# Kernel tuning notes

Measured on AMD Instinct MI355X. Metric: run time of the kernel, lower is better.

Reference implementation:

```python
import math
import jax
import jax.numpy as jnp
from jax import lax
import numpy as np

D_MODEL = 1024
BATCH = 4
SEQ = 4096
DEPTH = 2

GRID_W = 64

NA_HEADS = 8
NA_HEAD_DIM = 64
NA_WIN_ROWS = 8
NA_WIN_COLS = 16
NA_QBLOCK = 16
NA_KBLOCK = NA_QBLOCK + NA_WIN_COLS
WIDTH_A = NA_HEADS * NA_HEAD_DIM

GLA_HEADS = 4
GLA_DK = 64
GLA_DV = 128
GLA_RANK = 16
GLA_GATE_NORM = 16.0
WIDTH_B = GLA_HEADS * GLA_DV

HGRN_HEADS = 4
HGRN_DIM = 128
WIDTH_C = HGRN_HEADS * HGRN_DIM

SSD_HEADS = 8
SSD_HEAD_DIM = 64
SSD_GROUPS = 2
SSD_STATE = 128
SSD_CONV = 4
SSD_CHUNK = 64
WIDTH_D = SSD_HEADS * SSD_HEAD_DIM
SSD_CONV_CH = WIDTH_D + 2 * SSD_GROUPS * SSD_STATE
CONV_PAD = (SSD_CONV // 2, (SSD_CONV - 1) // 2)

REC_CHUNK = 16

N_EVEN = (DEPTH + 1) // 2
N_ODD = DEPTH // 2
EVEN_SPLITS = (WIDTH_A, WIDTH_A, WIDTH_A, WIDTH_A, GLA_HEADS * GLA_DK, GLA_HEADS * GLA_DK, WIDTH_B, WIDTH_B, GLA_RANK, GLA_RANK)
ODD_SPLITS = (WIDTH_C, WIDTH_C, WIDTH_C, WIDTH_C, WIDTH_C, WIDTH_D, SSD_CONV_CH, SSD_HEADS, SSD_HEADS)
EVEN_IN = 4 * WIDTH_A + 2 * GLA_HEADS * GLA_DK + 2 * WIDTH_B + 2 * GLA_RANK
ODD_IN = 5 * WIDTH_C + WIDTH_D + SSD_CONV_CH + 2 * SSD_HEADS

DEEPNORM_ALPHA = (2 * DEPTH) ** 0.25
DEEPNORM_BETA = (8 * DEPTH) ** -0.25
LN_EPS = 1e-5
RMS_EPS = 1e-6


def split_cols(t, sizes):
    idx = np.cumsum(np.array(sizes))[:-1].tolist()
    return jnp.split(t, idx, axis=-1)


def layer_norm(x, g, b):
    xf = x.astype(jnp.float32)
    mu = jnp.mean(xf, -1, keepdims=True)
    var = jnp.mean(jnp.square(xf - mu), -1, keepdims=True)
    return ((xf - mu) * lax.rsqrt(var + LN_EPS) * g + b).astype(x.dtype)


def rms_norm(x, g):
    xf = x.astype(jnp.float32)
    return xf * lax.rsqrt(jnp.mean(jnp.square(xf), -1, keepdims=True) + RMS_EPS) * g.astype(jnp.float32)


def neighbourhood_attention(q, k, v, rpb):
    bsz, seq, heads, dh = q.shape
    rows = seq // GRID_W
    kr = min(NA_WIN_ROWS, rows)
    ncb = GRID_W // NA_QBLOCK
    r = jnp.arange(rows)
    row_start = jnp.clip(r - kr // 2, 0, rows - kr)
    key_rows = row_start[:, None] + jnp.arange(kr)[None, :]
    blk_start = jnp.clip(jnp.arange(ncb) * NA_QBLOCK - NA_WIN_COLS // 2, 0, GRID_W - NA_KBLOCK)
    key_cols = blk_start[:, None] + jnp.arange(NA_KBLOCK)[None, :]
    q_cols = (jnp.arange(ncb) * NA_QBLOCK)[:, None] + jnp.arange(NA_QBLOCK)[None, :]
    col_start = jnp.clip(q_cols - NA_WIN_COLS // 2, 0, GRID_W - NA_WIN_COLS)
    kc = key_cols[:, None, :]
    cs = col_start[:, :, None]
    col_ok = (kc >= cs) & (kc < cs + NA_WIN_COLS)
    nk = kr * NA_KBLOCK
    valid = jnp.broadcast_to(col_ok[:, :, None, :], (ncb, NA_QBLOCK, kr, NA_KBLOCK)).reshape(ncb, NA_QBLOCK, nk)
    dr_idx = key_rows - r[:, None] + NA_WIN_ROWS - 1
    dc_idx = jnp.clip(kc - q_cols[:, :, None], 1 - NA_WIN_COLS, NA_WIN_COLS - 1) + NA_WIN_COLS - 1
    bias = rpb[:, dr_idx[:, None, None, :, None], dc_idx[None, :, :, None, :]]
    bias = bias.reshape(heads, rows, ncb, NA_QBLOCK, nk).transpose(1, 2, 0, 3, 4).astype(jnp.float32)
    k_grid = k.reshape(bsz, rows, GRID_W, heads, dh)
    v_grid = v.reshape(bsz, rows, GRID_W, heads, dh)
    g_r = key_rows[:, None, :, None]
    g_c = key_cols[None, :, None, :]
    kg = k_grid[:, g_r, g_c].reshape(bsz, rows, ncb, nk, heads, dh)
    vg = v_grid[:, g_r, g_c].reshape(bsz, rows, ncb, nk, heads, dh)
    qb = q.reshape(bsz, rows, ncb, NA_QBLOCK, heads, dh)
    s = jnp.einsum('brnqhd,brnkhd->brnhqk', qb, kg).astype(jnp.float32) * (dh ** -0.5) + bias[None]
    s = jnp.where(valid[None, None, :, None], s, -jnp.inf)
    p = jax.nn.softmax(s, axis=-1).astype(v.dtype)
    o = jnp.einsum('brnhqk,brnkhd->brnqhd', p, vg)
    return o.reshape(bsz, seq, heads, dh)


def chunked_gated_recurrence(q, k, v, log_f):
    bsz, heads, seq, kd = q.shape
    vd = v.shape[-1]
    n = seq // REC_CHUNK
    q, k, log_f = [t.astype(jnp.float32).reshape(bsz, heads, n, REC_CHUNK, kd) for t in (q, k, log_f)]
    v = v.astype(jnp.float32).reshape(bsz, heads, n, REC_CHUNK, vd)
    b = jnp.cumsum(log_f, axis=3)
    mask = jnp.tril(jnp.ones((REC_CHUNK, REC_CHUNK), dtype=bool))
    diff = b[:, :, :, :, None, :] - b[:, :, :, None, :, :]
    decay_ij = jnp.exp(jnp.where(mask[:, :, None], diff, -jnp.inf))
    attn = jnp.einsum('bhnik,bhnjk,bhnijk->bhnij', q, k, decay_ij)
    o = jnp.einsum('bhnij,bhnjv->bhniv', attn, v)
    b_last = b[:, :, :, -1:, :]
    u = jnp.einsum('bhnjk,bhnjv->bhnkv', k * jnp.exp(b_last - b), v)
    chunk_decay = jnp.exp(b_last[:, :, :, 0, :])

    def step(s, inp):
        d, u_n = inp
        return d[..., None] * s + u_n, s

    s0 = jnp.zeros((bsz, heads, kd, vd), jnp.float32)
    _, s_prev = lax.scan(step, s0, (jnp.moveaxis(chunk_decay, 2, 0), jnp.moveaxis(u, 2, 0)))
    s_prev = jnp.moveaxis(s_prev, 0, 2)
    o = o + jnp.einsum('bhnik,bhnkv->bhniv', q * jnp.exp(b), s_prev)
    return o.reshape(bsz, heads, seq, vd)


def bidir_gated_recurrence(q, v, k_fwd, lf_fwd, k_bwd, lf_bwd):
    rev = lambda t: jnp.flip(t, axis=2)
    fwd = chunked_gated_recurrence(q, k_fwd, v, lf_fwd)
    bwd = rev(chunked_gated_recurrence(rev(q), rev(k_bwd), rev(v), rev(lf_bwd)))
    return fwd + bwd


def ssd_chunked(x, a, bm, cm):
    bsz, seq, heads, hp = x.shape
    groups, ns = bm.shape[2], bm.shape[3]
    rep = heads // groups
    n = seq // SSD_CHUNK
    x = x.astype(jnp.float32).reshape(bsz, n, SSD_CHUNK, groups, rep, hp)
    a = a.astype(jnp.float32).reshape(bsz, n, SSD_CHUNK, groups, rep).transpose(0, 3, 4, 1, 2)
    bm = bm.astype(jnp.float32).reshape(bsz, n, SSD_CHUNK, groups, ns)
    cm = cm.astype(jnp.float32).reshape(bsz, n, SSD_CHUNK, groups, ns)
    a_cum = jnp.cumsum(a, axis=-1)
    mask = jnp.tril(jnp.ones((SSD_CHUNK, SSD_CHUNK), dtype=bool))
    seg = jnp.exp(jnp.where(mask, a_cum[..., :, None] - a_cum[..., None, :], -jnp.inf))
    cb = jnp.einsum('bnigs,bnjgs->bgnij', cm, bm)
    y = jnp.einsum('bgnij,bgrnij,bnjgrp->bnigrp', cb, seg, x)
    decay_states = jnp.exp(a_cum[..., -1:] - a_cum)
    states = jnp.einsum('bnjgs,bgrnj,bnjgrp->bngrps', bm, decay_states, x)
    chunk_decay = jnp.exp(a_cum[..., -1])

    def step(s, inp):
        d, st = inp
        return d[..., None, None] * s + st, s

    s0 = jnp.zeros((bsz, groups, rep, hp, ns), jnp.float32)
    _, s_prev = lax.scan(step, s0, (jnp.moveaxis(chunk_decay, 3, 0), jnp.moveaxis(states, 1, 0)))
    s_prev = jnp.moveaxis(s_prev, 0, 1)
    y = y + jnp.einsum('bnigs,bgrni,bngrps->bnigrp', cm, jnp.exp(a_cum), s_prev)
    return y.reshape(bsz, seq, heads, hp)


def even_mixer(h, w_in, rpb, gla_w_up, gla_b, gla_norm_g, w_out):
    bsz, seq, _ = h.shape
    aq, ak, av, ag, bq, bk, bv, bg, lr_f, lr_b = split_cols(h @ w_in, EVEN_SPLITS)

    def heads(t, nh):
        return t.reshape(bsz, seq, nh, -1)

    def bhld(t, nh):
        return heads(t, nh).transpose(0, 2, 1, 3)

    ya = neighbourhood_attention(heads(aq, NA_HEADS), heads(ak, NA_HEADS), heads(av, NA_HEADS), rpb)
    ya = ya.reshape(bsz, seq, WIDTH_A) * jax.nn.silu(ag)

    def log_gate(lr, d):
        z = (lr @ gla_w_up[d] + gla_b[d]).astype(jnp.float32)
        return bhld(jax.nn.log_sigmoid(z) / GLA_GATE_NORM, GLA_HEADS)

    qb = bhld(bq, GLA_HEADS) * (GLA_DK ** -0.5)
    kb = bhld(bk, GLA_HEADS)
    ob = bidir_gated_recurrence(qb, bhld(bv, GLA_HEADS), kb, log_gate(lr_f, 0), kb, log_gate(lr_b, 1))
    ob = rms_norm(ob, gla_norm_g).transpose(0, 2, 1, 3).reshape(bsz, seq, WIDTH_B)
    yb = ob.astype(h.dtype) * jax.nn.silu(bg)
    return jnp.concatenate([ya, yb], axis=-1) @ w_out


def odd_mixer(h, w_in, lb, hgrn_norm_g, conv_w, conv_b, dt_bias, a_log, d_skip, ssm_norm_g, w_out):
    bsz, seq, _ = h.shape
    cq, cf_f, cf_b, ci, cg, dz, dxbc, dt_f, dt_b = split_cols(h @ w_in, ODD_SPLITS)

    def bhld(t, nh):
        return t.reshape(bsz, seq, nh, -1).transpose(0, 2, 1, 3)

    log_lb = jnp.log(lb)
    log_ub = jnp.log1p(-lb)

    def forget(z):
        z = z.astype(jnp.float32)
        log_f = jnp.logaddexp(log_lb, log_ub + jax.nn.log_sigmoid(z))
        k = (1.0 - lb) * jax.nn.sigmoid(-z)
        return bhld(k, HGRN_HEADS), bhld(log_f, HGRN_HEADS)

    k_f, lf_f = forget(cf_f)
    k_b, lf_b = forget(cf_b)
    qc = bhld(cq, HGRN_HEADS) * (HGRN_DIM ** -0.5)
    oc = bidir_gated_recurrence(qc, bhld(ci, HGRN_HEADS), k_f, lf_f, k_b, lf_b)
    oc = rms_norm(oc, hgrn_norm_g).transpose(0, 2, 1, 3).reshape(bsz, seq, WIDTH_C)
    yc = oc.astype(h.dtype) * jax.nn.silu(cg)

    xbc = lax.conv_general_dilated(dxbc, conv_w[:, None, :], (1,), [CONV_PAD],
                                   dimension_numbers=('NWC', 'WIO', 'NWC'),
                                   feature_group_count=SSD_CONV_CH)
    xbc = jax.nn.silu(xbc + conv_b)
    xs, bm, cm = split_cols(xbc, (WIDTH_D, SSD_GROUPS * SSD_STATE, SSD_GROUPS * SSD_STATE))
    xs = xs.reshape(bsz, seq, SSD_HEADS, SSD_HEAD_DIM).astype(jnp.float32)
    bm = bm.reshape(bsz, seq, SSD_GROUPS, SSD_STATE)
    cm = cm.reshape(bsz, seq, SSD_GROUPS, SSD_STATE)

    def dir_inputs(dt_raw, d):
        dt = jax.nn.softplus(dt_raw.astype(jnp.float32) + dt_bias[d].astype(jnp.float32))
        return xs * dt[..., None], dt * (-jnp.exp(a_log[d].astype(jnp.float32)))

    x_fw, a_fw = dir_inputs(dt_f, 0)
    x_bw, a_bw = dir_inputs(dt_b, 1)
    rev = lambda t: jnp.flip(t, axis=1)
    y = (ssd_chunked(x_fw, a_fw, bm, cm)
         + rev(ssd_chunked(rev(x_bw), rev(a_bw), rev(bm), rev(cm)))
# ... rest of the reference not shown
```

## Files before the change

### kernel.hip

```cpp
#include <hip/hip_runtime.h>
#include <hip/hip_cooperative_groups.h>
#include <cstdio>
namespace cg = cooperative_groups;

typedef unsigned short bf16;
using bf16x8 = __attribute__((ext_vector_type(8))) short;
using f32x4 = __attribute__((ext_vector_type(4))) float;

#define M_TOK 16384
#define DM 1024
#define SEQ 4096
#define EVEN_N 3616
#define EVEN_NP 3712
#define ODD_N 4112
#define ODD_NP 4224
#define ALPHA 1.4142135623730951f

#define WS_MOD 0ull
#define WS_LB (WS_MOD + 98304ull)
#define WS_WEI (WS_LB + 2048ull)
#define WS_WEO (WS_WEI + 3712ull * 2048)
#define WS_WOI (WS_WEO + 1024ull * 2048)
#define WS_WOO (WS_WOI + 4224ull * 2048)
#define WS_H (WS_WOO + 1024ull * 2048)
#define WS_PROJ (WS_H + 16384ull * 2048)
#define WS_O (WS_PROJ + 16384ull * 4112 * 2)
#define WS_ST WS_O
#define WS_DEC (WS_O + 2ull * 16384 * 512 * 4)
#define WS_SSQ (WS_DEC + 2ull * 16 * 64 * 128 * 4)
#define WS_BAR (WS_SSQ + 2ull * 16384 * 4)
#define WS_END (WS_BAR + 16384ull)

struct P {
  const float *x, *c, *ada_w, *ada_b, *ln_g, *ln_b, *e_w_in, *e_rpb, *gla_w_up, *gla_b, *gla_g, *e_w_out;
  const float *o_w_in, *hgrn_lb, *hgrn_g, *conv_w, *conv_b, *dt_bias, *a_log, *d_skip, *ssm_g, *o_w_out;
  float* out;
  unsigned char* ws;
};

__device__ __forceinline__ bf16 f2bf(float f) {
  __bf16 h = (__bf16)f;
  return *(bf16*)&h;
}
using u32x4 = __attribute__((ext_vector_type(4))) unsigned;
__device__ __forceinline__ u32x4 gload16_asm(const void* ptr) {
  u32x4 r;
  asm volatile("global_load_dwordx4 %0, %1, off" : "=v"(r) : "v"(ptr));
  return r;
}
__device__ __forceinline__ float bf2f(bf16 h) { return __uint_as_float(((unsigned)h) << 16); }
__device__ __forceinline__ float silu_f(float v) { return v / (1.f + __expf(-v)); }
__device__ __forceinline__ float sigmoid_f(float v) { return 1.f / (1.f + __expf(-v)); }
__device__ __forceinline__ float log_sigmoid_f(float z) { return fminf(z, 0.f) - __logf(1.f + __expf(-fabsf(z))); }
__device__ __forceinline__ float softplus_f(float z) { return fmaxf(z, 0.f) + log1pf(__expf(-fabsf(z))); }
__device__ __forceinline__ float wave_sum(float v) {
#pragma unroll
  for (int o = 32; o > 0; o >>= 1) v += __shfl_xor(v, o, 64);
  return v;
}

__device__ __forceinline__ void transpose_item(const float* __restrict__ src, int N, bf16* __restrict__ dst, int li, unsigned char* smem) {
  float* tile = (float*)smem;
  const int tid = threadIdx.x;
  const int kt = li & 15, ntile = li >> 4;
#pragma unroll
  for (int i = 0; i < 16; ++i) {
    int row = i * 4 + (tid >> 6), col = tid & 63;
    int n = ntile * 64 + col;
    float v = (n < N) ? src[(size_t)(kt * 64 + row) * N + n] : 0.f;
    tile[row * 65 + col] = v;
  }
  __syncthreads();
#pragma unroll
  for (int i = 0; i < 16; ++i) {
    int r = i * 4 + (tid >> 6), cc = tid & 63;
    dst[(size_t)(ntile * 64 + r) * 1024 + kt * 64 + cc] = f2bf(tile[cc * 65 + r]);
  }
}

__device__ __forceinline__ void mod_item(const P& p, int idx, unsigned char* smem) {
  float* cond = (float*)smem;
  float* red = cond + 4096;
  const int tid = threadIdx.x;
  const int l = idx / 192, nc = idx % 192;
  for (int e = tid; e < 4096; e += 256) cond[e] = silu_f(p.c[e]);
  __syncthreads();
  const int kg = tid >> 4, col = tid & 15, n = nc * 16 + col;
  float a0 = 0.f, a1 = 0.f, a2 = 0.f, a3 = 0.f;
  const float* w = p.ada_w + (size_t)l * 1024 * 3072 + n;
#pragma unroll 16
  for (int k = kg * 64; k < kg * 64 + 64; ++k) {
    float wv = w[(size_t)k * 3072];
    a0 += cond[k] * wv; a1 += cond[1024 + k] * wv; a2 += cond[2048 + k] * wv; a3 += cond[3072 + k] * wv;
  }
  red[(kg * 4 + 0) * 16 + col] = a0; red[(kg * 4 + 1) * 16 + col] = a1;
  red[(kg * 4 + 2) * 16 + col] = a2; red[(kg * 4 + 3) * 16 + col] = a3;
  __syncthreads();
  if (tid < 64) {
    const int b = tid >> 4;
    float sum = 0.f;
#pragma unroll
    for (int q = 0; q < 16; ++q) sum += red[(q * 4 + b) * 16 + col];
    float* mod = (float*)(p.ws + WS_MOD);
    mod[(size_t)(l * 4 + b) * 3072 + n] = sum + p.ada_b[l * 3072 + n];
  }
}

__device__ __forceinline__ void phase_setup(const P& p, unsigned char* smem) {
  const int M0 = 384, T0 = M0 + 16 * 58, T1 = T0 + 256, T2 = T1 + 16 * 66, T3 = T2 + 256, T5 = T3 + 1;
  for (int it = blockIdx.x; it < T5; it += gridDim.x) {
    if (it < M0) mod_item(p, it, smem);
    else if (it < T0) transpose_item(p.e_w_in, EVEN_N, (bf16*)(p.ws + WS_WEI), it - M0, smem);
    else if (it < T1) transpose_item(p.e_w_out, 1024, (bf16*)(p.ws + WS_WEO), it - T0, smem);
    else if (it < T2) transpose_item(p.o_w_in, ODD_N, (bf16*)(p.ws + WS_WOI), it - T1, smem);
    else if (it < T3) transpose_item(p.o_w_out, 1024, (bf16*)(p.ws + WS_WOO), it - T2, smem);
    else {
      float* lbv = (float*)(p.ws + WS_LB);
      for (int j = threadIdx.x; j < 512; j += 256) {
        float a = p.hgrn_lb[j], bb = p.hgrn_lb[512 + j];
        lbv[j] = 1.f / (1.f + __expf(a - bb));
      }
    }
    __syncthreads();
  }
}

__device__ __forceinline__ void phase_h0(const P& p) {
  const float* mod = (const float*)(p.ws + WS_MOD);
  bf16* hb = (bf16*)(p.ws + WS_H);
  const size_t total = (size_t)M_TOK * 128;
  for (size_t i = (size_t)blockIdx.x * 256 + threadIdx.x; i < total; i += (size_t)gridDim.x * 256) {
    int m = (int)(i >> 7), n = (int)(i & 127) * 8, b = m >> 12;
    const float4* xp = (const float4*)(p.x + (size_t)m * 1024 + n);
    const float4* sh = (const float4*)(mod + (size_t)b * 3072 + n);
    const float4* sc = (const float4*)(mod + (size_t)b * 3072 + 1024 + n);
    float4 x0 = xp[0], x1 = xp[1], s0 = sh[0], s1 = sh[1], c0 = sc[0], c1 = sc[1];
    uint4 o;
    o.x = (unsigned)f2bf(x0.x * (1.f + c0.x) + s0.x) | ((unsigned)f2bf(x0.y * (1.f + c0.y) + s0.y) << 16);
    o.y = (unsigned)f2bf(x0.z * (1.f + c0.z) + s0.z) | ((unsigned)f2bf(x0.w * (1.f + c0.w) + s0.w) << 16);
    o.z = (unsigned)f2bf(x1.x * (1.f + c1.x) + s1.x) | ((unsigned)f2bf(x1.y * (1.f + c1.y) + s1.y) << 16);
    o.w = (unsigned)f2bf(x1.z * (1.f + c1.z) + s1.z) | ((unsigned)f2bf(x1.w * (1.f + c1.w) + s1.w) << 16);
    *(uint4*)(hb + (size_t)m * 1024 + n) = o;
  }
}

#define LSTR 64
template <int EPI>
__device__ __forceinline__ void gemm_tile(const bf16* __restrict__ A, const bf16* __restrict__ Bt, int m0, int n0,
                                          unsigned char* smem, bf16* __restrict__ C, int ldc, int nreal,
                                          const float* __restrict__ X, float* __restrict__ R, const float* __restrict__ gate) {
  bf16* As = (bf16*)smem;
  bf16* Bs = As + 2 * 128 * LSTR;
  const int tid = threadIdx.x, lane = tid & 63, wave = tid >> 6;
  const int wm = wave >> 1, wn = wave & 1;
  f32x4 acc[4][4];
#pragma unroll
  for (int i = 0; i < 4; ++i)
#pragma unroll
    for (int j = 0; j < 4; ++j) acc[i][j] = (f32x4){0.f, 0.f, 0.f, 0.f};
  u32x4 ra[3][4], rb[3][4];
  const int lrow = tid >> 3, lkc = tid & 7;
  const int lsw = (lkc ^ (lrow & 7)) * 8;
  const bf16* Ag = A + (size_t)(m0 + lrow) * 1024 + lkc * 8;
  const bf16* Bg = Bt + (size_t)(n0 + lrow) * 1024 + lkc * 8;
#pragma unroll
  for (int t = 0; t < 3; ++t)
#pragma unroll
    for (int i = 0; i < 4; ++i) {
      ra[t][i] = gload16_asm(Ag + (size_t)i * 32 * 1024 + t * 64);
      rb[t][i] = gload16_asm(Bg + (size_t)i * 32 * 1024 + t * 64);
    }
  asm volatile("s_waitcnt vmcnt(16)"
               : "+v"(ra[0][0]), "+v"(ra[0][1]), "+v"(ra[0][2]), "+v"(ra[0][3]), "+v"(rb[0][0]), "+v"(rb[0][1]), "+v"(rb[0][2]), "+v"(rb[0][3])
               :: "memory");
#pragma unroll
  for (int i = 0; i < 4; ++i) {
    *(u32x4*)(As + (lrow + i * 32) * LSTR + lsw) = ra[0][i];
    *(u32x4*)(Bs + (lrow + i * 32) * LSTR + lsw) = rb[0][i];
  }
  __syncthreads();
#pragma unroll
  for (int kt = 0; kt < 16; ++kt) {
    const int buf = kt & 1;
    if (kt + 1 < 16) {
      const int sn = (kt + 1) % 3;
      if (kt + 2 < 16) {
        asm volatile("s_waitcnt vmcnt(8)"
                     : "+v"(ra[sn][0]), "+v"(ra[sn][1]), "+v"(ra[sn][2]), "+v"(ra[sn][3]), "+v"(rb[sn][0]), "+v"(rb[sn][1]), "+v"(rb[sn][2]), "+v"(rb[sn][3])
                     :: "memory");
      } else {
        asm volatile("s_waitcnt vmcnt(0)"
                     : "+v"(ra[sn][0]), "+v"(ra[sn][1]), "+v"(ra[sn][2]), "+v"(ra[sn][3]), "+v"(rb[sn][0]), "+v"(rb[sn][1]), "+v"(rb[sn][2]), "+v"(rb[sn][3])
                     :: "memory");
      }
      bf16* Aw = As + (buf ^ 1) * 128 * LSTR;
      bf16* Bw = Bs + (buf ^ 1) * 128 * LSTR;
#pragma unroll
      for (int i = 0; i < 4; ++i) {
        *(u32x4*)(Aw + (lrow + i * 32) * LSTR + lsw) = ra[sn][i];
        *(u32x4*)(Bw + (lrow + i * 32) * LSTR + lsw) = rb[sn][i];
      }
    }
    if (kt + 3 < 16) {
#pragma unroll
      for (int i = 0; i < 4; ++i) {
        ra[kt % 3][i] = gload16_asm(Ag + (size_t)i * 32 * 1024 + (kt + 3) * 64);
        rb[kt % 3][i] = gload16_asm(Bg + (size_t)i * 32 * 1024 + (kt + 3) * 64);
      }
    }
    const bf16* Ab = As + buf * 128 * LSTR;
    const bf16* Bb = Bs + buf * 128 * LSTR;
#pragma unroll
    for (int s = 0; s < 2; ++s) {
      bf16x8 wf[4], xf[4];
#pragma unroll
      for (int i = 0; i < 4; ++i) {
        wf[i] = *(const bf16x8*)(Bb + (wn * 64 + i * 16 + (lane & 15)) * LSTR + (((s * 4 + (lane >> 4)) ^ (lane & 7)) * 8));
        xf[i] = *(const bf16x8*)(Ab + (wm * 64 + i * 16 + (lane & 15)) * LSTR + (((s * 4 + (lane >> 4)) ^ (lane & 7)) * 8));
      }
#pragma unroll
      for (int i = 0; i < 4; ++i)
#pragma unroll
        for (int j = 0; j < 4; ++j) acc[i][j] = __builtin_amdgcn_mfma_f32_16x16x32_bf16(wf[i], xf[j], acc[i][j], 0, 0, 0);
    }
    __syncthreads();
  }
#pragma unroll
  for (int i = 0; i < 4; ++i) {
    const int n = n0 + wn * 64 + i * 16 + (lane >> 4) * 4;
#pragma unroll
    for (int j = 0; j < 4; ++j) {
      const int m = m0 + wm * 64 + j * 16 + (lane & 15);
      f32x4 a = acc[i][j];
      if (EPI == 0) {
        if (n < nreal) {
          uint2 o;
          o.x = (unsigned)f2bf(a[0]) | ((unsigned)f2bf(a[1]) << 16);
          o.y = (unsigned)f2bf(a[2]) | ((unsigned)f2bf(a[3]) << 16);
          *(uint2*)(C + (size_t)m * ldc + n) = o;
        }
      } else {
        const int b = m >> 12;
        float4 xv = *(const float4*)(X + (size_t)m * 1024 + n);
        float4 g = *(const float4*)(gate + (size_t)b * 3072 + n);
        float4 o;
        o.x = ALPHA * xv.x + g.x * a[0];
        o.y = ALPHA * xv.y + g.y * a[1];
        o.z = ALPHA * xv.z + g.z * a[2];
        o.w = ALPHA * xv.w + g.w * a[3];
        *(float4*)(R + (size_t)m * 1024 + n) = o;
      }
    }
  }
}

template <int EPI>
__device__ __forceinline__ void phase_gemm(const bf16* A, const bf16* Bt, int ntn, unsigned char* smem, bf16* C, int ldc, int nreal,
                           const float* X, float* R, const float* gate) {
  const int total = (M_TOK / 128) * ntn;
  for (int t = blockIdx.x; t < total; t += gridDim.x) {
    int mt = t / ntn, nt = t % ntn;
    gemm_tile<EPI>(A, Bt, mt * 128, nt * 128, smem, C, ldc, nreal, X, R, gate);
  }
}

__device__ __forceinline__ void phase_ln(const P& p, int l, bool write_h) {
  const float* mod = (const float*)(p.ws + WS_MOD);
  bf16* hb = (bf16*)(p.ws + WS_H);
  const int lane = threadIdx.x & 63, wave = threadIdx.x >> 6;
  const float* g = p.ln_g + l * 1024;
  const float* bb = p.ln_b + l * 1024;
  for (int row = blockIdx.x * 4 + wave; row < M_TOK; row += gridDim.x * 4) {
    float* rp = p.out + (size_t)row * 1024;
    float4 v[4];
    float s = 0.f;
#pragma unroll
    for (int q = 0; q < 4; ++q) {
      v[q] = *(const float4*)(rp + (lane + 64 * q) * 4);
      s += v[q].x + v[q].y + v[q].z + v[q].w;
    }
    const float mu = wave_sum(s) * (1.f / 1024.f);
    float s2 = 0.f;
#pragma unroll
    for (int q = 0; q < 4; ++q) {
      float a = v[q].x - mu, b2 = v[q].y - mu, c2 = v[q].z - mu, d2 = v[q].w - mu;
      s2 += a * a + b2 * b2 + c2 * c2 + d2 * d2;
    }
    const float rstd = rsqrtf(wave_sum(s2) * (1.f / 1024.f) + 1e-5f);
    const int b = row >> 12;
#pragma unroll
    for (int q = 0; q < 4; ++q) {
      const int n = (lane + 64 * q) * 4;
      float4 gg = *(const float4*)(g + n), be = *(const float4*)(bb + n);
      float4 o;
      o.x = (v[q].x - mu) * rstd * gg.x + be.x;
      o.y = (v[q].y - mu) * rstd * gg.y + be.y;
      o.z = (v[q].z - mu) * rstd * gg.z + be.z;
      o.w = (v[q].w - mu) * rstd * gg.w + be.w;
      *(float4*)(rp + n) = o;
      if (write_h) {
        const float* md = mod + (size_t)(4 + b) * 3072;
        float4 sh = *(const float4*)(md + n), sc = *(const float4*)(md + 1024 + n);
        uint2 hh;
        hh.x = (unsigned)f2bf(o.x * (1.f + sc.x) + sh.x) | ((unsigned)f2bf(o.y * (1.f + sc.y) + sh.y) << 16);
        hh.y = (unsigned)f2bf(o.z * (1.f + sc.z) + sh.z) | ((unsigned)f2bf(o.w * (1.f + sc.w) + sh.w) << 16);
        *(uint2*)(hb + (size_t)row * 1024 + n) = hh;
      }
    }
  }
}

__device__ __forceinline__ void na_item(const P& p, int item, unsigned char* smem) {
  const int h = item & 7, r = (item >> 3) & 63, b = item >> 9;
  bf16* VT = (bf16*)smem;
  float* RPB = (float*)(VT + 64 * 520);
  const bf16* projb = (const bf16*)(p.ws + WS_PROJ) + (size_t)b * 4096 * EVEN_N;
  bf16* yb = (bf16*)(p.ws + WS_H);
  const int tid = threadIdx.x, lane = tid & 63, n = tid >> 6;
  const int q = lane & 15, g4 = lane >> 4;
  int rs = r - 4; rs = rs < 0 ? 0 : (rs > 56 ? 56 : rs);
#pragma unroll 4
  for (int i = 0; i < 16; ++i) {
    const int pair = i * 256 + tid, key = pair & 511, ch = pair >> 9;
    const int tok = (rs + (key >> 6)) * 64 + (key & 63);
    uint4 u = *(const uint4*)(projb + (size_t)tok * EVEN_N + 1024 + h * 64 + ch * 8);
    bf16* dst = VT + (ch * 8) * 520 + key;
    dst[0 * 520] = (bf16)(u.x & 0xffffu); dst[1 * 520] = (bf16)(u.x >> 16);
    dst[2 * 520] = (bf16)(u.y & 0xffffu); dst[3 * 520] = (bf16)(u.y >> 16);
    dst[4 * 520] = (bf16)(u.z & 0xffffu); dst[5 * 520] = (bf16)(u.z >> 16);
    dst[6 * 520] = (bf16)(u.w & 0xffffu); dst[7 * 520] = (bf16)(u.w >> 16);
  }
  for (int i = tid; i < 465; i += 256) RPB[i] = p.e_rpb[h * 465 + i];
  const int qcol = n * 16 + q;
  const int qtok = r * 64 + qcol;
  const int bs = n == 0 ? 0 : (n == 1 ? 8 : (n == 2 ? 24 : 32));
  const bf16x8 qf0 = *(const bf16x8*)(projb + (size_t)qtok * EVEN_N + h * 64 + g4 * 8);
  const bf16x8 qf1 = *(const bf16x8*)(projb + (size_t)qtok * EVEN_N + h * 64 + 32 + g4 * 8);
  f32x4 st[16];
#pragma unroll
  for (int tt = 0; tt < 16; ++tt) {
    const int ktok = (rs + (tt >> 1)) * 64 + bs + (tt & 1) * 16 + q;
    const bf16* kp = projb + (size_t)ktok * EVEN_N + 512 + h * 64 + g4 * 8;
    bf16x8 kf0 = *(const bf16x8*)kp, kf1 = *(const bf16x8*)(kp + 32);
    f32x4 z = (f32x4){0.f, 0.f, 0.f, 0.f};
    z = __builtin_amdgcn_mfma_f32_16x16x32_bf16(kf0, qf0, z, 0, 0, 0);
    st[tt] = __builtin_amdgcn_mfma_f32_16x16x32_bf16(kf1, qf1, z, 0, 0, 0);
  }
  __syncthreads();
  int cs = qcol - 8; cs = cs < 0 ? 0 : (cs > 48 ? 48 : cs);
  float mx = -1e30f;
#pragma unroll
  for (int tt = 0; tt < 16; ++tt) {
    const float* brow = RPB + (rs + (tt >> 1) - r + 7) * 31;
#pragma unroll
    for (int rr = 0; rr < 4; ++rr) {
      const int kcol = bs + (tt & 1) * 16 + g4 * 4 + rr;
      const bool valid = (kcol >= cs) && (kcol < cs + 16);
      int dc = kcol - qcol + 15; dc = dc < 0 ? 0 : (dc > 30 ? 30 : dc);
      const float sc = valid ? st[tt][rr] * 0.125f + brow[dc] : -1e30f;
      st[tt][rr] = sc;
      mx = fmaxf(mx, sc);
    }
  }
  mx = fmaxf(mx, __shfl_xor(mx, 16, 64));
  mx = fmaxf(mx, __shfl_xor(mx, 32, 64));
  float lsum = 0.f;
#pragma unroll
  for (int tt = 0; tt < 16; ++tt)
#pragma unroll
    for (int rr = 0; rr < 4; ++rr) {
      const float pe = __expf(st[tt][rr] - mx);
      st[tt][rr] = pe;
      lsum += pe;
    }
  lsum += __shfl_xor(lsum, 16, 64);
  lsum += __shfl_xor(lsum, 32, 64);
  f32x4 ot[4];
#pragma unroll
  for (int dt = 0; dt < 4; ++dt) ot[dt] = (f32x4){0.f, 0.f, 0.f, 0.f};
#pragma unroll
  for (int kr = 0; kr < 8; ++kr) {
    uint4 pw;
    pw.x = (unsigned)f2bf(st[2 * kr][0]) | ((unsigned)f2bf(st[2 * kr][1]) << 16);
    pw.y = (unsigned)f2bf(st[2 * kr][2]) | ((unsigned)f2bf(st[2 * kr][3]) << 16);
    pw.z = (unsigned)f2bf(st[2 * kr + 1][0]) | ((unsigned)f2bf(st[2 * kr + 1][1]) << 16);
    pw.w = (unsigned)f2bf(st[2 * kr + 1][2]) | ((unsigned)f2bf(st[2 * kr + 1][3]) << 16);
    const bf16x8 pf = *(bf16x8*)&pw;
#pragma unroll
    for (int dt = 0; dt < 4; ++dt) {
      const bf16* vp = VT + (dt * 16 + q) * 520 + kr * 64 + bs + g4 * 4;
      uint2 lo = *(const uint2*)vp, hi = *(const uint2*)(vp + 16);
      uint4 vw; vw.x = lo.x; vw.y = lo.y; vw.z = hi.x; vw.w = hi.y;
      ot[dt] = __builtin_amdgcn_mfma_f32_16x16x32_bf16(*(bf16x8*)&vw, pf, ot[dt], 0, 0, 0);
    }
  }
  const float inv = 1.f / lsum;
#pragma unroll
  for (int dt = 0; dt < 4; ++dt) {
    const int d0 = dt * 16 + g4 * 4;
    uint2 gu = *(const uint2*)(projb + (size_t)qtok * EVEN_N + 1536 + h * 64 + d0);
    f32x4 y;
    y[0] = ot[dt][0] * inv * silu_f(__uint_as_float(gu.x << 16));
    y[1] = ot[dt][1] * inv * silu_f(__uint_as_float(gu.x & 0xffff0000u));
    y[2] = ot[dt][2] * inv * silu_f(__uint_as_float(gu.y << 16));
    y[3] = ot[dt][3] * inv * silu_f(__uint_as_float(gu.y & 0xffff0000u));
    uint2 o;
    o.x = (unsigned)f2bf(y[0]) | ((unsigned)f2bf(y[1]) << 16);
    o.y = (unsigned)f2bf(y[2]) | ((unsigned)f2bf(y[3]) << 16);
    *(uint2*)(yb + ((size_t)b * 4096 + qtok) * 1024 + h * 64 + d0) = o;
  }
}

template <int K, int MODE>
struct GateC {
  float w[16];
// ... 612 lines not shown
            const bool valid = dir ? (j >= i) : (j <= i);
            const float arg = fminf(aci - ACUM[c * 64 + j], 0.f);
            m[r] = valid ? gt[jt][r] * __expf(arg) * DTV[c * 64 + j] : 0.f;
          }
          *(uint2*)(AI + i * 72 + j0) = pack4(m);
        }
      }
      __syncthreads();
#pragma unroll
      for (int ks = 0; ks < 2; ++ks) {
        bf16x8 xf = *(const bf16x8*)(XT + (wave * 16 + (lane & 15)) * 72 + ks * 32 + (lane >> 4) * 8);
#pragma unroll
        for (int it = 0; it < 4; ++it) {
          bf16x8 af = *(const bf16x8*)(AI + (it * 16 + (lane & 15)) * 72 + ks * 32 + (lane >> 4) * 8);
          o[it] = __builtin_amdgcn_mfma_f32_16x16x32_bf16(xf, af, o[it], 0, 0, 0);
        }
      }
      f32x4 tI[4];
#pragma unroll
      for (int it = 0; it < 4; ++it) tI[it] = (f32x4){0.f, 0.f, 0.f, 0.f};
      asm volatile("s_waitcnt vmcnt(0)" : "+v"(stf[0]), "+v"(stf[1]), "+v"(stf[2]), "+v"(stf[3]) :: "memory");
#pragma unroll
      for (int ks = 0; ks < 4; ++ks) {
        bf16x8 sf = *(bf16x8*)&stf[ks];
#pragma unroll
        for (int it = 0; it < 4; ++it) {
          bf16x8 cf = *(const bf16x8*)(CI + (it * 16 + (lane & 15)) * 136 + ks * 32 + (lane >> 4) * 8);
          tI[it] = __builtin_amdgcn_mfma_f32_16x16x32_bf16(sf, cf, tI[it], 0, 0, 0);
        }
      }
#pragma unroll
      for (int it = 0; it < 4; ++it) {
        const float ea = __expf(ACUM[c * 64 + it * 16 + (lane & 15)]);
#pragma unroll
        for (int r = 0; r < 4; ++r) o[it][r] += ea * tI[it][r];
      }
      __syncthreads();
    }
    {
      const float dsk = p.d_skip[head];
      const int p0 = wave * 16 + (lane >> 4) * 4;
      float4 gg = *(const float4*)(p.ssm_g + head * 64 + p0);
#pragma unroll
      for (int it = 0; it < 4; ++it) {
        const int i = it * 16 + (lane & 15);
        const size_t tok = (size_t)b * 4096 + blk * 64 + i;
        uint2 zu = *(const uint2*)(projb + (size_t)(blk * 64 + i) * ODD_N + 2560 + head * 64 + p0);
        f32x4 y;
        y[0] = (o[it][0] + dsk * bf2f(XT[(p0 + 0) * 72 + i])) * silu_f(__uint_as_float(zu.x << 16));
        y[1] = (o[it][1] + dsk * bf2f(XT[(p0 + 1) * 72 + i])) * silu_f(__uint_as_float(zu.x & 0xffff0000u));
        y[2] = (o[it][2] + dsk * bf2f(XT[(p0 + 2) * 72 + i])) * silu_f(__uint_as_float(zu.y << 16));
        y[3] = (o[it][3] + dsk * bf2f(XT[(p0 + 3) * 72 + i])) * silu_f(__uint_as_float(zu.y & 0xffff0000u));
        ssq_acc[it] += y[0] * y[0] + y[1] * y[1] + y[2] * y[2] + y[3] * y[3];
        y[0] *= gg.x; y[1] *= gg.y; y[2] *= gg.z; y[3] *= gg.w;
        *(uint2*)(yb + tok * 1024 + 512 + head * 64 + p0) = pack4(y);
      }
    }
    __syncthreads();
  }
#pragma unroll
  for (int it = 0; it < 4; ++it) {
    float s = ssq_acc[it];
    s += __shfl_xor(s, 16, 64);
    s += __shfl_xor(s, 32, 64);
    if (lane < 16) SSQ[wave * 64 + it * 16 + lane] = s;
  }
  __syncthreads();
  if (tid < 64) {
    float* ssqp = (float*)(p.ws + WS_SSQ);
    ssqp[(size_t)g * M_TOK + (size_t)b * 4096 + blk * 64 + tid] = SSQ[tid] + SSQ[64 + tid] + SSQ[128 + tid] + SSQ[192 + tid];
  }
}

__device__ __forceinline__ void phase_ssd_norm(const P& p) {
  const float* ssqp = (const float*)(p.ws + WS_SSQ);
  bf16* yb = (bf16*)(p.ws + WS_H);
  const int total = M_TOK * 64;
  for (int idx = blockIdx.x * 256 + threadIdx.x; idx < total; idx += gridDim.x * 256) {
    const int tok = idx >> 6, c8 = (idx & 63) * 8;
    const float rs = rsqrtf((ssqp[tok] + ssqp[M_TOK + tok]) * (1.f / 512.f) + 1e-6f);
    uint4* ptr = (uint4*)(yb + (size_t)tok * 1024 + 512 + c8);
    uint4 u = *ptr, w;
    w.x = (unsigned)f2bf(__uint_as_float(u.x << 16) * rs) | ((unsigned)f2bf(__uint_as_float(u.x & 0xffff0000u) * rs) << 16);
    w.y = (unsigned)f2bf(__uint_as_float(u.y << 16) * rs) | ((unsigned)f2bf(__uint_as_float(u.y & 0xffff0000u) * rs) << 16);
    w.z = (unsigned)f2bf(__uint_as_float(u.z << 16) * rs) | ((unsigned)f2bf(__uint_as_float(u.z & 0xffff0000u) * rs) << 16);
    w.w = (unsigned)f2bf(__uint_as_float(u.w << 16) * rs) | ((unsigned)f2bf(__uint_as_float(u.w & 0xffff0000u) * rs) << 16);
    *ptr = w;
  }
}


#define XB_TMO      128
#define XB_XCNT(j)  (256  + 64 * (j))
#define XB_XSUB(j)  (1280 + 64 * (j))
#define XB_XGEN(j)  (2304 + 64 * (j))
#define XB_TOP      3328
#define XB_TOPGEN   3392
#define XCD_BAR_WORDS 3456
#define XB_SPIN_CAP (1u << 18)
#define LAS __attribute__((address_space(3)))
__device__ __forceinline__ unsigned xb_ld(unsigned* p) { return __hip_atomic_load(p, __ATOMIC_RELAXED, __HIP_MEMORY_SCOPE_AGENT); }
__device__ __forceinline__ unsigned xb_add(unsigned* p, unsigned v) { return __hip_atomic_fetch_add(p, v, __ATOMIC_RELAXED, __HIP_MEMORY_SCOPE_AGENT); }
__device__ __forceinline__ unsigned xb_xcc_id() { return (unsigned)__builtin_amdgcn_s_getreg((3 << 11) | 20) & 0xFu; }
#define XB_SPIN(cond, bar) do { unsigned _sp = 0; while (cond) { __builtin_amdgcn_s_sleep(1); \
    if ((++_sp & 255u) == 0u) { if (xb_ld(&(bar)[XB_TMO])) break; if (_sp > XB_SPIN_CAP) { atomicAdd(&(bar)[XB_TMO], 1u); break; } } } } while (0)
struct XcdBarrier { unsigned* bar; unsigned x; volatile LAS unsigned* st; };
__device__ __forceinline__ XcdBarrier xcd_barrier_post(unsigned* bar, volatile LAS unsigned* st) {
  XcdBarrier b; b.bar = bar; b.x = xb_xcc_id(); b.st = st;
  if (threadIdx.x == 0) (void)xb_add(&bar[XB_XCNT(b.x)], 1u);
  return b;
}
__device__ __forceinline__ void xcd_barrier_complete(unsigned* bar, unsigned x, unsigned& nloc, unsigned& nx) {
  const unsigned G = gridDim.x * gridDim.y * gridDim.z;
  unsigned sum, cnt, mine, sp = 0u;
  for (;;) {
    sum = 0u; cnt = 0u; mine = 0u;
#pragma unroll
    for (unsigned j = 0; j < 16; ++j) { const unsigned c = xb_ld(&bar[XB_XCNT(j)]); sum += c; cnt += (c > 0u) ? 1u : 0u; mine = (j == x) ? c : mine; }
    if (sum == G) break;
    __builtin_amdgcn_s_sleep(1);
    if ((++sp & 255u) == 0u) { if (xb_ld(&bar[XB_TMO])) break; if (sp > XB_SPIN_CAP) { atomicAdd(&bar[XB_TMO], 1u); break; } }
  }
  nloc = mine > 0u ? mine : 1u; nx = cnt > 0u ? cnt : 1u;
}
__device__ __forceinline__ void xcd_barrier(const XcdBarrier& b) {
  asm volatile("s_waitcnt vmcnt(0)" ::: "memory");
  __syncthreads();
  if (threadIdx.x == 0) {
    unsigned* bar = b.bar;
    __builtin_amdgcn_s_waitcnt(0);
    unsigned nloc = b.st[0], nx = b.st[1];
    if (nloc == 0u) { xcd_barrier_complete(bar, b.x, nloc, nx); b.st[0] = nloc; b.st[1] = nx; }
    const unsigned old = xb_add(&bar[XB_XSUB(b.x)], 1u);
    const unsigned gen = old / nloc;
    if (old + 1u == (gen + 1u) * nloc) {
      __builtin_amdgcn_fence(__ATOMIC_RELEASE, "agent");
      asm volatile("s_waitcnt vmcnt(0)" ::: "memory");
      const unsigned og = xb_add(&bar[XB_TOP], 1u);
      const unsigned tg = og / nx;
      if (og + 1u == (tg + 1u) * nx) xb_add(&bar[XB_TOPGEN], 1u);
      else XB_SPIN(xb_ld(&bar[XB_TOPGEN]) == tg, bar);
      __builtin_amdgcn_fence(__ATOMIC_ACQUIRE, "agent");
      xb_add(&bar[XB_XGEN(b.x)], 1u);
      asm volatile("s_waitcnt vmcnt(0)" ::: "memory");
    } else {
      XB_SPIN(xb_ld(&bar[XB_XGEN(b.x)]) == gen, bar);
      __builtin_amdgcn_fence(__ATOMIC_ACQUIRE, "agent");
      asm volatile("s_waitcnt vmcnt(0)" ::: "memory");
    }
  }
  __syncthreads();
}

#define NPHASE 18
#ifndef REPG
#define REPG 1
#endif
#ifndef REPN
#define REPN 1
#endif
#ifndef REP3
#define REP3 1
#endif
#ifndef REPS
#define REPS 1
#endif
#ifndef REPR
#define REPR 1
#endif
__global__ void __launch_bounds__(256, 2) mega(P p, int ph_lo, int ph_hi) {
  __shared__ __align__(16) unsigned char smem[73728 + 16];
  cg::grid_group grid = cg::this_grid();
  if (ph_lo < 0) grid.sync();
  if (threadIdx.x == 0) *(uint4*)(smem + 73728) = make_uint4(0u, 0u, 0u, 0u);
  __syncthreads();
  XcdBarrier xb = xcd_barrier_post((unsigned*)(p.ws + WS_BAR), (volatile LAS unsigned*)(smem + 73728));
  const float* mod = (const float*)(p.ws + WS_MOD);
#define IN(k) (ph_lo <= (k) && (k) < ph_hi)
#define SYNC(k) if (IN(k) && (k) + 1 < ph_hi) xcd_barrier(xb);
  if (IN(0)) phase_setup(p, smem);
  SYNC(0)
  if (IN(1)) phase_h0(p);
  SYNC(1)
  if (IN(2)) for (int rep = 0; rep < REPG; ++rep)
    phase_gemm<0>((const bf16*)(p.ws + WS_H), (const bf16*)(p.ws + WS_WEI), EVEN_NP / 128, smem,
                  (bf16*)(p.ws + WS_PROJ), EVEN_N, EVEN_N, nullptr, nullptr, nullptr);
  SYNC(2)
  if (IN(3)) {
    for (int it = blockIdx.x; it < 1024 + 2048 * REPN; it += gridDim.x) {
      if (it < 1024) rec_pass1_item<64, 0>(p, it, smem); else na_item(p, (it - 1024) & 2047, smem);
      __syncthreads();
    }
  }
  SYNC(3)
  if (IN(4)) phase_rec_scan<64>(p);
  SYNC(4)
  if (IN(5)) {
    for (int it = blockIdx.x; it < 1024 * REPR; it += gridDim.x) { rec_pass3_item<64, 0>(p, it & 1023, smem); __syncthreads(); }
  }
  SYNC(5)
  if (IN(6))
    phase_gemm<1>((const bf16*)(p.ws + WS_H), (const bf16*)(p.ws + WS_WEO), 8, smem, nullptr, 0, 0, p.x, p.out,
                  mod + 2048);
  SYNC(6)
  if (IN(7)) phase_ln(p, 0, true);
  SYNC(7)
  if (IN(8)) for (int rep = 0; rep < REPG; ++rep)
    phase_gemm<0>((const bf16*)(p.ws + WS_H), (const bf16*)(p.ws + WS_WOI), ODD_NP / 128, smem,
                  (bf16*)(p.ws + WS_PROJ), ODD_N, ODD_N, nullptr, nullptr, nullptr);
  SYNC(8)
  if (IN(9)) {
    for (int it = blockIdx.x; it < 1024 * REPR; it += gridDim.x) { rec_pass1_item<128, 1>(p, it & 1023, smem); __syncthreads(); }
  }
  SYNC(9)
  if (IN(10)) phase_rec_scan<128>(p);
  SYNC(10)
  if (IN(11)) {
    for (int it = blockIdx.x; it < 1024 * REP3 * REPR; it += gridDim.x) { rec_pass3_item<128, 1>(p, it & 1023, smem); __syncthreads(); }
  }
  SYNC(11)
  if (IN(12)) {
    for (int it = blockIdx.x; it < 512 * REPS; it += gridDim.x) { ssd_pass1_item(p, it & 511, smem); __syncthreads(); }
  }
  SYNC(12)
  if (IN(13)) phase_ssd_scan(p);
  SYNC(13)
  if (IN(14)) {
    for (int it = blockIdx.x; it < 512 * REPS; it += gridDim.x) { ssd_pass3_item(p, it & 511, smem); __syncthreads(); }
  }
  SYNC(14)
  if (IN(15)) phase_ssd_norm(p);
  SYNC(15)
  if (IN(16))
    phase_gemm<1>((const bf16*)(p.ws + WS_H), (const bf16*)(p.ws + WS_WOO), 8, smem, nullptr, 0, 0, p.out, p.out,
                  mod + 4 * 3072 + 2048);
  SYNC(16)
  if (IN(17)) phase_ln(p, 1, false);
}

extern "C" void kernel_launch(void* const* d_in, const int* in_sizes, int n_in, void* d_out, int out_size, void* d_ws,
                              size_t ws_size, hipStream_t stream) {
  static int grid_blocks = 0;
  if (!grid_blocks) {
    int dev = 0, cus = 0, per_cu = 0;
    hipGetDevice(&dev);
    hipDeviceGetAttribute(&cus, hipDeviceAttributeMultiprocessorCount, dev);
    hipOccupancyMaxActiveBlocksPerMultiprocessor(&per_cu, mega, 256, 0);
    if (per_cu < 1) per_cu = 1;
    if (per_cu > 2) per_cu = 2;
    grid_blocks = cus * per_cu;
    if (n_in != 22 || ws_size < WS_END) {
      fprintf(stderr, "kernel_launch: unexpected n_in %d / ws_size %zu (need %llu)\n", n_in, ws_size, (unsigned long long)WS_END);
      grid_blocks = -1;
    }
  }
  if (grid_blocks < 0) return;
  P p{};
  const float** f = (const float**)&p;
  for (int i = 0; i < 22; ++i) f[i] = (const float*)d_in[i];
  p.out = (float*)d_out;
  p.ws = (unsigned char*)d_ws;
#if 1
  if (hipMemsetAsync((char*)d_ws + WS_BAR, 0, 16384, stream) != hipSuccess) { fprintf(stderr, "memset of barrier words failed\n"); return; }
  int lo = 0, hi = NPHASE;
  void* args[] = {&p, &lo, &hi};
  hipError_t e = hipLaunchCooperativeKernel((void*)mega, dim3(grid_blocks), dim3(256), args, 0, stream);
  if (e != hipSuccess) fprintf(stderr, "cooperative launch failed: %s (grid %d)\n", hipGetErrorString(e), grid_blocks);
#else
  for (int ph = 0; ph < NPHASE; ++ph) hipLaunchKernelGGL(mega, dim3(grid_blocks), dim3(256), 0, stream, p, ph, ph + 1);
#endif
}
```

Measured before the change: 1.327 ms.

## Fuse SSD RMS-norm into output GEMM and overlap odd-weight transposes with NA

Removes the standalone SSD norm phase. The per-row RMS scale is applied inside the odd output GEMM: accumulators are rescaled at the K-midpoint so the HGRN half stays unscaled while the SSD half gets the rsqrt factor, which saves one grid barrier and one pass over the activations. The odd-layer weight transposes move out of setup and run alongside the neighbourhood-attention items after the recurrence scan, filling otherwise idle blocks. The in-GEMM rescale relies on the norm gain already being folded into the weights and on the unnormalised SSD output already being stored in H, which cannot be checked from the visible code.

```diff
diff --git a/kernel.hip b/kernel.hip
--- a/kernel.hip
+++ b/kernel.hip
@@ -15,6 +15,24 @@
 #define ODD_N 4112
 #define ODD_NP 4224
 #define ALPHA 1.4142135623730951f
+#ifndef REPG
+#define REPG 1
+#endif
+#ifndef REPN
+#define REPN 1
+#endif
+#ifndef REP3
+#define REP3 1
+#endif
+#ifndef REPS
+#define REPS 1
+#endif
+#ifndef REP0
+#define REP0 1
+#endif
+#ifndef REPR
+#define REPR 1
+#endif
 
 #define WS_MOD 0ull
 #define WS_LB (WS_MOD + 98304ull)
@@ -107,13 +125,12 @@
 }
 
 __device__ __forceinline__ void phase_setup(const P& p, unsigned char* smem) {
-  const int M0 = 384, T0 = M0 + 16 * 58, T1 = T0 + 256, T2 = T1 + 16 * 66, T3 = T2 + 256, T5 = T3 + 1;
+  const int M0 = 384, T0 = M0 + 16 * 58, T1 = T0 + 256, T5 = T1 + 1;
+  for (int rep = 0; rep < REP0; ++rep)
   for (int it = blockIdx.x; it < T5; it += gridDim.x) {
     if (it < M0) mod_item(p, it, smem);
     else if (it < T0) transpose_item(p.e_w_in, EVEN_N, (bf16*)(p.ws + WS_WEI), it - M0, smem);
     else if (it < T1) transpose_item(p.e_w_out, 1024, (bf16*)(p.ws + WS_WEO), it - T0, smem);
-    else if (it < T2) transpose_item(p.o_w_in, ODD_N, (bf16*)(p.ws + WS_WOI), it - T1, smem);
-    else if (it < T3) transpose_item(p.o_w_out, 1024, (bf16*)(p.ws + WS_WOO), it - T2, smem);
     else {
       float* lbv = (float*)(p.ws + WS_LB);
       for (int j = threadIdx.x; j < 512; j += 256) {
@@ -148,7 +165,8 @@
 template <int EPI>
 __device__ __forceinline__ void gemm_tile(const bf16* __restrict__ A, const bf16* __restrict__ Bt, int m0, int n0,
                                           unsigned char* smem, bf16* __restrict__ C, int ldc, int nreal,
-                                          const float* __restrict__ X, float* __restrict__ R, const float* __restrict__ gate) {
+                                          const float* __restrict__ X, float* __restrict__ R, const float* __restrict__ gate,
+                                          const float* __restrict__ ssqp = nullptr) {
   bf16* As = (bf16*)smem;
   bf16* Bs = As + 2 * 128 * LSTR;
   const int tid = threadIdx.x, lane = tid & 63, wave = tid >> 6;
@@ -158,6 +176,14 @@
   for (int i = 0; i < 4; ++i)
 #pragma unroll
     for (int j = 0; j < 4; ++j) acc[i][j] = (f32x4){0.f, 0.f, 0.f, 0.f};
+  float rsv[4] = {1.f, 1.f, 1.f, 1.f};
+  if (EPI == 2) {
+#pragma unroll
+    for (int j = 0; j < 4; ++j) {
+      const int m = m0 + wm * 64 + j * 16 + (lane & 15);
+      rsv[j] = rsqrtf((ssqp[m] + ssqp[M_TOK + m]) * (1.f / 512.f) + 1e-6f);
+    }
+  }
   u32x4 ra[3][4], rb[3][4];
   const int lrow = tid >> 3, lkc = tid & 7;
   const int lsw = (lkc ^ (lrow & 7)) * 8;
@@ -210,6 +236,14 @@
     }
     const bf16* Ab = As + buf * 128 * LSTR;
     const bf16* Bb = Bs + buf * 128 * LSTR;
+    if (EPI == 2 && kt == 8) {
+#pragma unroll
+      for (int j = 0; j < 4; ++j) {
+        const float inv = 1.f / rsv[j];
+#pragma unroll
+        for (int i = 0; i < 4; ++i) { acc[i][j][0] *= inv; acc[i][j][1] *= inv; acc[i][j][2] *= inv; acc[i][j][3] *= inv; }
+      }
+    }
 #pragma unroll
     for (int s = 0; s < 2; ++s) {
       bf16x8 wf[4], xf[4];
@@ -232,6 +266,7 @@
     for (int j = 0; j < 4; ++j) {
       const int m = m0 + wm * 64 + j * 16 + (lane & 15);
       f32x4 a = acc[i][j];
+      if (EPI == 2) { a[0] *= rsv[j]; a[1] *= rsv[j]; a[2] *= rsv[j]; a[3] *= rsv[j]; }
       if (EPI == 0) {
         if (n < nreal) {
           uint2 o;
@@ -256,11 +291,11 @@
 
 template <int EPI>
 __device__ __forceinline__ void phase_gemm(const bf16* A, const bf16* Bt, int ntn, unsigned char* smem, bf16* C, int ldc, int nreal,
-                           const float* X, float* R, const float* gate) {
+                           const float* X, float* R, const float* gate, const float* ssqp = nullptr) {
   const int total = (M_TOK / 128) * ntn;
   for (int t = blockIdx.x; t < total; t += gridDim.x) {
     int mt = t / ntn, nt = t % ntn;
-    gemm_tile<EPI>(A, Bt, mt * 128, nt * 128, smem, C, ldc, nreal, X, R, gate);
+    gemm_tile<EPI>(A, Bt, mt * 128, nt * 128, smem, C, ldc, nreal, X, R, gate, ssqp);
   }
 }
 
@@ -1179,22 +1214,7 @@
   __syncthreads();
 }
 
-#define NPHASE 18
-#ifndef REPG
-#define REPG 1
-#endif
-#ifndef REPN
-#define REPN 1
-#endif
-#ifndef REP3
-#define REP3 1
-#endif
-#ifndef REPS
-#define REPS 1
-#endif
-#ifndef REPR
-#define REPR 1
-#endif
+#define NPHASE 17
 __global__ void __launch_bounds__(256, 2) mega(P p, int ph_lo, int ph_hi) {
   __shared__ __align__(16) unsigned char smem[73728 + 16];
   cg::grid_group grid = cg::this_grid();
@@ -1214,13 +1234,18 @@
                   (bf16*)(p.ws + WS_PROJ), EVEN_N, EVEN_N, nullptr, nullptr, nullptr);
   SYNC(2)
   if (IN(3)) {
-    for (int it = blockIdx.x; it < 1024 + 2048 * REPN; it += gridDim.x) {
-      if (it < 1024) rec_pass1_item<64, 0>(p, it, smem); else na_item(p, (it - 1024) & 2047, smem);
+    for (int it = blockIdx.x; it < 1024; it += gridDim.x) { rec_pass1_item<64, 0>(p, it, smem); __syncthreads(); }
+  }
+  SYNC(3)
+  if (IN(4)) {
+    phase_rec_scan<64>(p);
+    for (int it = blockIdx.x; it < 2048 * REPN + 16 * 66 + 256; it += gridDim.x) {
+      if (it < 2048 * REPN) na_item(p, it & 2047, smem);
+      else if (it < 2048 * REPN + 16 * 66) transpose_item(p.o_w_in, ODD_N, (bf16*)(p.ws + WS_WOI), it - 2048 * REPN, smem);
+      else transpose_item(p.o_w_out, 1024, (bf16*)(p.ws + WS_WOO), it - 2048 * REPN - 16 * 66, smem);
       __syncthreads();
     }
   }
-  SYNC(3)
-  if (IN(4)) phase_rec_scan<64>(p);
   SYNC(4)
   if (IN(5)) {
     for (int it = blockIdx.x; it < 1024 * REPR; it += gridDim.x) { rec_pass3_item<64, 0>(p, it & 1023, smem); __syncthreads(); }
@@ -1256,13 +1281,11 @@
     for (int it = blockIdx.x; it < 512 * REPS; it += gridDim.x) { ssd_pass3_item(p, it & 511, smem); __syncthreads(); }
   }
   SYNC(14)
-  if (IN(15)) phase_ssd_norm(p);
+  if (IN(15))
+    phase_gemm<2>((const bf16*)(p.ws + WS_H), (const bf16*)(p.ws + WS_WOO), 8, smem, nullptr, 0, 0, p.out, p.out,
+                  mod + 4 * 3072 + 2048, (const float*)(p.ws + WS_SSQ));
   SYNC(15)
-  if (IN(16))
-    phase_gemm<1>((const bf16*)(p.ws + WS_H), (const bf16*)(p.ws + WS_WOO), 8, smem, nullptr, 0, 0, p.out, p.out,
-                  mod + 4 * 3072 + 2048);
-  SYNC(16)
-  if (IN(17)) phase_ln(p, 1, false);
+  if (IN(16)) phase_ln(p, 1, false);
 }
 
 extern "C" void kernel_launch(void* const* d_in, const int* in_sizes, int n_in, void* d_out, int out_size, void* d_ws,
```

After: 1.308 ms. About the same (-1.5%).
